# Optimization experiments

Hardware: AMD Instinct MI355X
Metric: run time of the kernel (lower is better)

Reference implementation:

```python
"""One layer of a hybrid decoder trunk (Hymba-style parallel head groups).

Per layer:
  h  = RMSNorm(x)
  [diff-attn q/k/v | retention q/k/v/gate] = h @ W_in   (one combined projection)
  A  = differential attention (4 heads, ALiBi, causal) -> per-head RMSNorm * (1 - lambda_init)
  R  = multi-scale retention (4 heads, chunkwise recurrent, causal) -> per-head RMSNorm * swish(gate)
  x  = x + concat(A, R) @ W_o
  x  = x + CrossAttn(RMSNorm(x), RMSNorm(mem))   (4 heads over 256 memory tokens)
  x  = x + SwiGLU(RMSNorm(x))
out = RMSNorm_final(x)

Inputs: x (BATCH, SEQ, D_MODEL), mem (BATCH, 256, D_MODEL), per-layer weights stacked on a
leading DEPTH axis. Output: (BATCH, SEQ, D_MODEL).
"""
import math
import jax, jax.numpy as jnp
from jax import lax
import numpy as np

D_MODEL = 2048
BATCH = 4
SEQ = 2048
DEPTH = 1

MEM_LEN = 256
DA_HEADS = 4
DA_HEAD_DIM = 128
DA_V_DIM = 2 * DA_HEAD_DIM
RET_HEADS = 4
RET_QK_DIM = 128
RET_V_DIM = 256
MIX_WIDTH = DA_HEADS * DA_V_DIM + RET_HEADS * RET_V_DIM
COL_SIZES = (
    DA_HEADS * 2 * DA_HEAD_DIM,
    DA_HEADS * 2 * DA_HEAD_DIM,
    DA_HEADS * DA_V_DIM,
    RET_HEADS * RET_QK_DIM,
    RET_HEADS * RET_QK_DIM,
    RET_HEADS * RET_V_DIM,
    RET_HEADS * RET_V_DIM,
)
IN_COLS = sum(COL_SIZES)
XATTN_HEADS = 4
XATTN_HEAD_DIM = D_MODEL // XATTN_HEADS
D_FF = ((8 * D_MODEL + 3 * 256 - 1) // (3 * 256)) * 256
BLOCK = 128
CHUNK = 128
NORM_EPS = 1e-6
NEG_INF = -1e30


def rmsnorm(x, g=None, eps=NORM_EPS):
    x32 = x.astype(jnp.float32)
    y = x32 * lax.rsqrt(jnp.mean(x32 * x32, axis=-1, keepdims=True) + eps)
    if g is not None:
        y = y * g.astype(jnp.float32)
    return y.astype(x.dtype)


def alibi_slopes(n_heads):
    return jnp.asarray(2.0 ** (-8.0 * np.arange(1, n_heads + 1) / n_heads), dtype=jnp.float32)


def retention_log_gammas(n_heads):
    return jnp.asarray(np.log(1.0 - 2.0 ** (-5.0 - np.arange(n_heads))), dtype=jnp.float32)


def split_cols(p):
    out, start = [], 0
    for size in COL_SIZES:
        out.append(p[..., start:start + size])
        start += size
    return out


def diff_attention(q, k, v, lam, slopes):
    """q, k: (B,S,H,2,d); v: (B,S,H,2d); causal, ALiBi on both maps. -> (B,S,H,2d)"""
    b, s, h, _, d = q.shape
    nb = s // BLOCK
    scale = d ** -0.5
    qb = q.reshape(b, nb, BLOCK, h, 2, d).transpose(1, 0, 2, 3, 4, 5)
    kpos = jnp.arange(s)
    lam32 = lam.astype(jnp.float32)

    def one_block(args):
        qi, i = args
        qpos = i * BLOCK + jnp.arange(BLOCK)
        sc = jnp.einsum('bqhcd,bkhcd->bhcqk', qi, k).astype(jnp.float32) * scale
        dist = (qpos[:, None] - kpos[None, :]).astype(jnp.float32)
        bias = -slopes[:, None, None, None] * dist
        sc = jnp.where(dist >= 0, sc + bias, NEG_INF)
        p = jax.nn.softmax(sc, axis=-1)
        a = p[:, :, 0] - lam32 * p[:, :, 1]
        return jnp.einsum('bhqk,bkhe->bqhe', a.astype(v.dtype), v)

    out = lax.map(one_block, (qb, jnp.arange(nb)))
    return out.transpose(1, 0, 2, 3, 4).reshape(b, s, h, v.shape[-1])


def retention(q, k, v, log_gamma):
    """Chunkwise-recurrent multi-scale retention. q,k: (B,S,H,dk); v: (B,S,H,dv) -> (B,S,H,dv)"""
    b, s, h, dk = q.shape
    dv = v.shape[-1]
    n = s // CHUNK
    f32 = jnp.float32
    qc = q.astype(f32).reshape(b, n, CHUNK, h, dk).transpose(1, 0, 2, 3, 4)
    kc = (k.astype(f32) * dk ** -0.5).reshape(b, n, CHUNK, h, dk).transpose(1, 0, 2, 3, 4)
    vc = v.astype(f32).reshape(b, n, CHUNK, h, dv).transpose(1, 0, 2, 3, 4)
    idx = jnp.arange(CHUNK, dtype=f32)
    diff = idx[:, None] - idx[None, :]
    intra = jnp.where(diff >= 0, jnp.exp(log_gamma[:, None, None] * jnp.maximum(diff, 0.0)), 0.0)
    q_decay = jnp.exp(log_gamma[None, :] * (idx[:, None] + 1.0))[None, :, :, None]
    k_decay = jnp.exp(log_gamma[None, :] * (CHUNK - 1.0 - idx[:, None]))[None, :, :, None]
    chunk_decay = jnp.exp(log_gamma * CHUNK)[None, :, None, None]

    def step(state, inp):
        qi, ki, vi = inp
        scores = jnp.einsum('bihd,bjhd->bhij', qi, ki) * intra
        inner = jnp.einsum('bhij,bjhe->bihe', scores, vi)
        cross = jnp.einsum('bihd,bhde->bihe', qi, state) * q_decay
        new_state = state * chunk_decay + jnp.einsum('bjhd,bjhe->bhde', ki * k_decay, vi)
        return new_state, inner + cross

    state0 = jnp.zeros((b, h, dk, dv), f32)
    _, out = lax.scan(step, state0, (qc, kc, vc))
    return out.transpose(1, 0, 2, 3, 4).reshape(b, s, h, dv).astype(q.dtype)


def setup_inputs(seed: int = 0) -> dict:
    key = jax.random.key(seed)
    ks = jax.random.split(key, 24)
    f32 = jnp.float32

    def w(k, shape, fan_in):
        return jax.random.normal(k, shape, f32) * fan_in ** -0.5

    def gain(k, shape):
        return 1.0 + 0.02 * jax.random.normal(k, shape, f32)

    return {
        "x": jax.random.normal(ks[0], (BATCH, SEQ, D_MODEL), f32),
        "mem": jax.random.normal(ks[1], (BATCH, MEM_LEN, D_MODEL), f32),
        "norm_mix_g": gain(ks[2], (DEPTH, D_MODEL)),
        "w_in": w(ks[3], (DEPTH, D_MODEL, IN_COLS), D_MODEL),
        "lambda_q1": 0.1 * jax.random.normal(ks[4], (DEPTH, DA_HEAD_DIM), f32),
        "lambda_k1": 0.1 * jax.random.normal(ks[5], (DEPTH, DA_HEAD_DIM), f32),
        "lambda_q2": 0.1 * jax.random.normal(ks[6], (DEPTH, DA_HEAD_DIM), f32),
        "lambda_k2": 0.1 * jax.random.normal(ks[7], (DEPTH, DA_HEAD_DIM), f32),
        "da_subln_g": gain(ks[8], (DEPTH, DA_V_DIM)),
        "w_o": w(ks[9], (DEPTH, MIX_WIDTH, D_MODEL), MIX_WIDTH),
        "norm_x_g": gain(ks[10], (DEPTH, D_MODEL)),
        "norm_mem_g": gain(ks[11], (DEPTH, D_MODEL)),
        "w_xq": w(ks[12], (DEPTH, D_MODEL, D_MODEL), D_MODEL),
        "w_xk": w(ks[13], (DEPTH, D_MODEL, D_MODEL), D_MODEL),
        "w_xv": w(ks[14], (DEPTH, D_MODEL, D_MODEL), D_MODEL),
        "w_xo": w(ks[15], (DEPTH, D_MODEL, D_MODEL), D_MODEL),
        "norm_ffn_g": gain(ks[16], (DEPTH, D_MODEL)),
        "w_gate": w(ks[17], (DEPTH, D_MODEL, D_FF), D_MODEL),
        "w_up": w(ks[18], (DEPTH, D_MODEL, D_FF), D_MODEL),
        "w_down": w(ks[19], (DEPTH, D_FF, D_MODEL), D_FF),
        "norm_f_g": gain(ks[20], (D_MODEL,)),
    }


def reference(x, mem, norm_mix_g, w_in, lambda_q1, lambda_k1, lambda_q2, lambda_k2,
              da_subln_g, w_o, norm_x_g, norm_mem_g, w_xq, w_xk, w_xv, w_xo,
              norm_ffn_g, w_gate, w_up, w_down, norm_f_g):
    b, s, _ = x.shape
    slopes = alibi_slopes(DA_HEADS)
    log_gamma = retention_log_gammas(RET_HEADS)
    for l in range(DEPTH):
        lam_init = 0.8 - 0.6 * math.exp(-0.3 * l)
        h = rmsnorm(x, norm_mix_g[l])
        proj = h @ w_in[l]
        dq, dk, dv, rq, rk, rv, rg = split_cols(proj)
        lam = (jnp.exp(jnp.sum(lambda_q1[l] * lambda_k1[l]))
               - jnp.exp(jnp.sum(lambda_q2[l] * lambda_k2[l])) + lam_init)
        da = diff_attention(dq.reshape(b, s, DA_HEADS, 2, DA_HEAD_DIM),
                            dk.reshape(b, s, DA_HEADS, 2, DA_HEAD_DIM),
                            dv.reshape(b, s, DA_HEADS, DA_V_DIM), lam, slopes)
        da = rmsnorm(da, da_subln_g[l]) * (1.0 - lam_init)
        ret = retention(rq.reshape(b, s, RET_HEADS, RET_QK_DIM),
                        rk.reshape(b, s, RET_HEADS, RET_QK_DIM),
                        rv.reshape(b, s, RET_HEADS, RET_V_DIM), log_gamma)
        ret = rmsnorm(ret).reshape(b, s, RET_HEADS * RET_V_DIM) * jax.nn.silu(rg)
        mixed = jnp.concatenate([da.reshape(b, s, DA_HEADS * DA_V_DIM), ret], axis=-1)
        x = x + mixed @ w_o[l]
        hx = rmsnorm(x, norm_x_g[l])
        hm = rmsnorm(mem, norm_mem_g[l])
        xq = (hx @ w_xq[l]).reshape(b, s, XATTN_HEADS, XATTN_HEAD_DIM)
        xk = (hm @ w_xk[l]).reshape(b, MEM_LEN, XATTN_HEADS, XATTN_HEAD_DIM)
        xv = (hm @ w_xv[l]).reshape(b, MEM_LEN, XATTN_HEADS, XATTN_HEAD_DIM)
        sc = jnp.einsum('bqhd,bkhd->bhqk', xq, xk).astype(jnp.float32) * XATTN_HEAD_DIM ** -0.5
        p = jax.nn.softmax(sc, axis=-1).astype(x.dtype)
        xo = jnp.einsum('bhqk,bkhd->bqhd', p, xv).reshape(b, s, D_MODEL)
        x = x + xo @ w_xo[l]
        hf = rmsnorm(x, norm_ffn_g[l])
        x = x + (jax.nn.silu(hf @ w_gate[l]) * (hf @ w_up[l])) @ w_down[l]
    return rmsnorm(x, norm_f_g)
```

## Files before the change

### kernel.hip

```cpp
#include <hip/hip_runtime.h>
#include <cstdio>
#include <cstdint>
namespace pg8 {
#define PG8_LAS __attribute__((address_space(3)))
typedef unsigned short bf16_t;
typedef short bf16x8 __attribute__((ext_vector_type(8)));
typedef float f32x4 __attribute__((ext_vector_type(4)));
typedef unsigned u32x4 __attribute__((ext_vector_type(4)));
constexpr int BM = 256, BK = 64, HALF = 128, HTB = HALF * BK * 2  , STAGE_BYTES = 8 * HTB, NXCD = 8, WGM = 8;

__host__ __device__ __forceinline__ int lds_byte(int r, int c) { const int st = (r >> 4) * 2 + (c >> 5), rr = r & 15, cc = c & 31, ob = rr * 64 + cc * 2; return st * 1024 + (ob ^ (((ob >> 9) & 1) << 5)); }
__host__ __device__ __forceinline__ void stage_rc(int b, int& R, int& C) { const int st = b / 1024, sb = b % 1024, swz = sb ^ (((sb >> 9) & 1) << 5); R = (st >> 1) * 16 + swz / 64; C = (st & 1) * 32 + (swz % 64) / 2; }
__host__ __device__ __forceinline__ int perm32(int rho) { const int n = rho >> 4, i = rho & 15; return 8 * (i >> 2) + 4 * n + (i & 3); }

struct Unit { int pm, pn; };
struct Gemm { const bf16_t* A; const bf16_t* Bt; int M, N, K; };

struct StaticOrder {
    int nM, nN, nwg, G, c;
    __host__ __device__ void init(int M, int N, int G_, int c_) { nM = M / BM; nN = N / BM; nwg = nM * nN; G = G_; c = c_; }
    __host__ __device__ bool next(int i, Unit& u) const {
        const long L = (long)i * G + c; if (L >= nwg) return false;
        int wgid = (int)L; { const int q = nwg / NXCD, r = nwg % NXCD, xcd = wgid % NXCD, off = wgid / NXCD; wgid = (xcd < r ? xcd * (q + 1) : r * (q + 1) + (xcd - r) * q) + off; }
        const int nig = WGM * nN, gid = wgid / nig, fm = gid * WGM, gsz = (nM - fm) < WGM ? (nM - fm) : WGM;
// ... 85 lines not shown

template <bool BASE_F32> struct EpiResB {
    static constexpr bool PERM = true, AFTER_DRAIN = false;
    const float* basef; const bf16_t* baseb; bf16_t* xo; float* ssq; int ldc;
    __device__ __forceinline__ void operator()(const f32x4 (&acc)[2][2][4][2], const Unit& u, int wr, int wc, int fr, int fq) const {
        const int row0 = u.pm * BM + wr * 64 + fr, col0 = u.pn * BM + wc * 32 + 8 * fq;
#pragma unroll
        for (int ai = 0; ai < 2; ++ai)
#pragma unroll
            for (int m = 0; m < 4; ++m) { const int row = row0 + ai * HALF + m * 16; const size_t off = (size_t)row * ldc + col0; float s = 0.f;
#pragma unroll
                for (int bj = 0; bj < 2; ++bj) { const size_t o2 = off + bj * HALF; f32x4 b0, b1;
                    if (BASE_F32) { b0 = *(const f32x4*)(basef + o2); b1 = *(const f32x4*)(basef + o2 + 4); }
                    else { const u32x4 w = *(const u32x4*)(baseb + o2);
                        b0 = (f32x4){__uint_as_float(w.x << 16), __uint_as_float(w.x & 0xffff0000u), __uint_as_float(w.y << 16), __uint_as_float(w.y & 0xffff0000u)};
                        b1 = (f32x4){__uint_as_float(w.z << 16), __uint_as_float(w.z & 0xffff0000u), __uint_as_float(w.w << 16), __uint_as_float(w.w & 0xffff0000u)}; }
                    const f32x4 v0 = b0 + acc[ai][bj][m][0], v1 = b1 + acc[ai][bj][m][1];
                    s += ((v0[0] * v0[0] + v0[1] * v0[1]) + (v0[2] * v0[2] + v0[3] * v0[3])) + ((v1[0] * v1[0] + v1[1] * v1[1]) + (v1[2] * v1[2] + v1[3] * v1[3]));
                    u32x4 w; w.x = cvt_pk_bf16(v0[0], v0[1]); w.y = cvt_pk_bf16(v0[2], v0[3]); w.z = cvt_pk_bf16(v1[0], v1[1]); w.w = cvt_pk_bf16(v1[2], v1[3]);
                    *(u32x4*)(xo + o2) = w; }
                s += __int_as_float(__builtin_amdgcn_ds_swizzle(__float_as_int(s), (16 << 10) | 0x1f)); { auto rr = __builtin_amdgcn_permlane32_swap(__float_as_uint(s), __float_as_uint(s), false, false); s = __uint_as_float(rr[0]) + __uint_as_float(rr[1]); }
                if (fq == 0) atomicAdd(ssq + row, s);
                if (m & 1) asm volatile("" ::: "memory"); }
    }
};
template <class Epi, class Sched, bool ALIGN_EPI = false, bool SP2 = false>
__device__ __forceinline__ void gemm_phase(PG8_LAS unsigned char* lds, const Gemm g, const Sched& S, const Epi& E, const int wave_id) {
    int lane_; asm volatile("v_mbcnt_lo_u32_b32 %0, -1, 0\n\tv_mbcnt_hi_u32_b32 %0, -1, %0" : "=v"(lane_)); const int tid_ = wave_id * 64 + lane_;
    const int tid = tid_, wid = wave_id, lane = tid & 63, wr = wid >> 2, wc = wid & 3, fr = lane & 15, fq = lane >> 4;
    const int K = g.K, nt = K / BK;
    unsigned voffA[2], voffB[2];
#pragma unroll
    for (int i = 0; i < 2; ++i) { int R, C; stage_rc(tid * 16 + i * 8192, R, C); const int Rb = Epi::PERM ? ((R & ~31) + perm32(R & 31)) : R;
        voffA[i] = (unsigned)(R * K + C) * 2u; voffB[i] = (unsigned)(Rb * K + C) * 2u; }
    const size_t kstep = (size_t)(BK * 2);
    const size_t hstep = (size_t)HALF * K * 2;
    const size_t tstep = 2 * hstep;
    const unsigned ldsw = (unsigned)wid * 1024u;
    const int aoff = lds_byte(wr * 64 + fr, fq * 8), boff = lds_byte(wc * 32 + fr, fq * 8);
#define PG8_SA(b, h) (((b) * 2 + (h)) * HTB)
#define PG8_SB(b, h) ((4 + (b) * 2 + (h)) * HTB)
#define PG8_STAGE(bufoff, gbase, voff) do { _Pragma("unroll") for (int _i = 0; _i < 2; ++_i) \
        __builtin_amdgcn_global_load_lds((const unsigned*)((const char*)(gbase) + (voff)[_i]), (PG8_LAS unsigned*)(lds + (bufoff) + ldsw + _i * 8192), 16, 0, 0); } while (0)
#define PG8_LDA(dst, b, h) do { _Pragma("unroll") for (int m = 0; m < 4; ++m) _Pragma("unroll") for (int k = 0; k < 2; ++k) dst[m][k] = *(const PG8_LAS bf16x8*)(lds + PG8_SA(b, h) + aoff + m * 2048 + k * 1024); } while (0)
#define PG8_LDB(dst, b, h) do { _Pragma("unroll") for (int n = 0; n < 2; ++n) _Pragma("unroll") for (int k = 0; k < 2; ++k) dst[n][k] = *(const PG8_LAS bf16x8*)(lds + PG8_SB(b, h) + boff + n * 2048 + k * 1024); } while (0)
#define PG8_MMA(ai, bj, At, Bt) do { __builtin_amdgcn_s_setprio(1); _Pragma("unroll") for (int m = 0; m < 4; ++m) _Pragma("unroll") for (int n = 0; n < 2; ++n) _Pragma("unroll") for (int k = 0; k < 2; ++k) \
// ... 324 lines not shown
    for (int j = 0; j < MEMLEN; ++j) { const float a = as[j]; const v4u w = *(const v4u*)(vb + (size_t)j * 4096);
        o[0] += a * bflo(w.x); o[1] += a * bfhi(w.x); o[2] += a * bflo(w.y); o[3] += a * bfhi(w.y); o[4] += a * bflo(w.z); o[5] += a * bfhi(w.z); o[6] += a * bflo(w.w); o[7] += a * bfhi(w.w); }
    v4u w; w.x = pk2(o[0], o[1]); w.y = pk2(o[2], o[3]); w.z = pk2(o[4], o[5]); w.w = pk2(o[6], o[7]);
    *(v4u*)(XO + rowq + 8 * lane) = w;
    LDS_WAIT(); asm volatile("" ::: "memory");
}


namespace att {
typedef short bf16x8 __attribute__((ext_vector_type(8)));
typedef short s16x4 __attribute__((ext_vector_type(4)));
typedef float f32x16 __attribute__((ext_vector_type(16)));
typedef unsigned u32x4 __attribute__((ext_vector_type(4)));
#define ATT_SBAR() __builtin_amdgcn_sched_barrier(0)
__device__ __forceinline__ int crow(int r, int hi) { return (r & 3) + 8 * (r >> 2) + 4 * hi; }
__device__ __forceinline__ unsigned cvtpk(float lo, float hi) { unsigned r; asm volatile("v_cvt_pk_bf16_f32 %0, %1, %2" : "=v"(r) : "v"(lo), "v"(hi)); return r; }
#define ATT_KSWZ(row, colB) ((row) * 256 + ((colB) ^ (((row) & 7) << 4)))
__device__ __forceinline__ int v_rd_base(int lane) { return ((lane & 3) << 3) | (((lane >> 2) & 3) << 6) | (((lane >> 4) & 1) << 5) | (((lane >> 5) & 1) << 8); }
__device__ __forceinline__ s16x4 vtr(const LAS unsigned char* p) { return __builtin_bit_cast(s16x4, __builtin_amdgcn_ds_read_tr16_b64_v4i16((LAS s16x4*)p)); }
#define ATT_PK4(P, BASE, OUT) do { unsigned a0_ = att::cvtpk(P[BASE + 0], P[BASE + 1]), a1_ = att::cvtpk(P[BASE + 2], P[BASE + 3]);   \
    unsigned b0_ = att::cvtpk(P[BASE + 4], P[BASE + 5]), b1_ = att::cvtpk(P[BASE + 6], P[BASE + 7]);                              \
    auto r0_ = __builtin_amdgcn_permlane32_swap(a0_, b0_, false, false); auto r1_ = __builtin_amdgcn_permlane32_swap(a1_, b1_, false, false); \
    att::u32x4 w_ = {r0_[0], r1_[0], r0_[1], r1_[1]}; OUT = __builtin_bit_cast(att::bf16x8, w_); } while (0)
__device__ __forceinline__ void glds16(const void* gsrc, LAS unsigned char* lds_dst) { __builtin_amdgcn_global_load_lds((const unsigned*)gsrc, (LAS unsigned*)lds_dst, 16, 0, 0); }
__device__ __forceinline__ void k_src(int n, int L, int& row, int& chunk) { row = 4 * n + (L >> 4); chunk = (L & 15) ^ (row & 7); }
template <int NCB> __device__ __forceinline__ void v_src(int n, int L, int& key, int& col) {
    const int off = n * 1024 + 16 * L, s = off >> 9, within = off & 511, kk7 = within >> 6, col8 = (within & 63) >> 1;
    const int kk = ((s / NCB) << 3) | kk7; key = (kk & ~0xC) | ((kk & 4) << 1) | ((kk & 8) >> 1); col = (s % NCB) * 32 + col8;
}
__device__ __forceinline__ float halfmax(float m) { auto rr = __builtin_amdgcn_permlane32_swap(__float_as_uint(m), __float_as_uint(m), false, false); return fmaxf(__uint_as_float(rr[0]), __uint_as_float(rr[1])); }
__device__ __forceinline__ float halfsum(float m) { auto rr = __builtin_amdgcn_permlane32_swap(__float_as_uint(m), __float_as_uint(m), false, false); return __uint_as_float(rr[0]) + __uint_as_float(rr[1]); }

__device__ __forceinline__ void stage_voffs(int lane, unsigned pitch, unsigned& vk0, unsigned& vk1, unsigned& vv) {
    vk0 = (unsigned)(lane >> 4) * pitch + (unsigned)(((lane & 15) ^ ((lane >> 4) & 7)) * 16);
    vk1 = (unsigned)(lane >> 4) * pitch + (unsigned)(((lane & 15) ^ ((4 + (lane >> 4)) & 7)) * 16);
    vv = (unsigned)(((lane >> 4) & 1) * 8 + ((lane >> 2) & 3)) * pitch + (unsigned)(((lane >> 5) * 32 + 8 * (lane & 3)) * 2);
}
__device__ __forceinline__ void xattn_stage(LAS unsigned char* buf, const bf16* XKV, int b, int h, int c, int wid, unsigned vk0, unsigned vk1, unsigned vv) {
    const char* base = (const char*)(XKV + (size_t)(b * MEMLEN) * 4096 + h * 512);
    if (c < 4) {
#pragma unroll
        for (int t = 0; t < 8; ++t) glds16(base + (size_t)((32 * wid + 4 * t) * 8192 + c * 256) + ((t & 1) ? vk1 : vk0), buf + (wid * 8 + t) * 1024);
    } else {
#pragma unroll
        for (int t = 0; t < 8; ++t) glds16(base + (size_t)((32 * wid + 16 * (t >> 2) + 4 * ((t >> 1) & 1)) * 8192 + (2048 + (c - 4) * 128 + 64 * (t & 1)) * 2) + vv, buf + (wid * 8 + t) * 1024);
    }
// ... 36 lines not shown
        for (int r = 0; r < 16; ++r) mx = fmaxf(mx, p[kb][r]);
    mx = halfmax(mx);
    const float mC = -mx * C; float sum = 0.f;
#pragma unroll
    for (int kb = 0; kb < 8; ++kb)
#pragma unroll
        for (int r = 0; r < 16; ++r) { p[kb][r] = __builtin_amdgcn_exp2f(fmaf(p[kb][r], C, mC)); sum += p[kb][r]; }
    sum = halfsum(sum);
    const float inv = 1.0f / sum;
    bf16x8 pa[16];
#pragma unroll
    for (int kb = 0; kb < 8; ++kb) {
#pragma unroll
        for (int r = 0; r < 16; ++r) p[kb][r] *= inv;
        ATT_PK4(p[kb], 0, pa[2 * kb]); ATT_PK4(p[kb], 8, pa[2 * kb + 1]);
    }
    const int vb = v_rd_base(lane);
#pragma unroll 1
    for (int c = 4; c < 8; ++c) {
        LAS unsigned char* cur = L + (c & 1) * 65536; LAS unsigned char* nxt = L + ((c + 1) & 1) * 65536;
        if (c < 7) xattn_stage(nxt, XKV, b, h, c + 1, wid, vk0, vk1, vv);
        f32x16 o[4];
#pragma unroll
        for (int d0 = 0; d0 < 4; ++d0) { o[d0] = f32x16{};
#pragma unroll
            for (int ks = 0; ks < 16; ++ks) {
                const s16x4 lo = vtr(cur + vb + d0 * 512 + ks * 4096), hh = vtr(cur + vb + d0 * 512 + ks * 4096 + 2048);
                const bf16x8 vf = {lo[0], lo[1], lo[2], lo[3], hh[0], hh[1], hh[2], hh[3]};
                o[d0] = __builtin_amdgcn_mfma_f32_32x32x16_bf16(pa[ks], vf, o[d0], 0, 0, 0); } }
        bf16* Ow = XO + row0 * DM + h * 512 + (c - 4) * 128 + r32;
#pragma unroll
        for (int r = 0; r < 16; ++r)
#pragma unroll
            for (int d0 = 0; d0 < 4; ++d0) Ow[(size_t)crow(r, hi) * DM + d0 * 32] = (bf16)f2bf(o[d0][r]);
        asm volatile("s_waitcnt vmcnt(0)" ::: "memory"); __syncthreads();
    }
}

template <int MODE> __device__ __forceinline__ void causal_stage(LAS unsigned char* buf, const bf16* PROJ, int b, int h, int j, int wid, unsigned vk0, unsigned vk1, unsigned vv) {
    const char* base = (const char*)(PROJ + (size_t)(b * SEQ + 64 * j) * INC);
#pragma unroll
    for (int t = 0; t < 2; ++t) { const int n = 2 * wid + t; const size_t ro = (size_t)(8 * wid + 4 * t) * (INC * 2); const unsigned vk = t ? vk1 : vk0;
        if (MODE == 0) { glds16(base + ro + (1024 + h * 256) * 2 + vk, buf + n * 1024); glds16(base + ro + (1024 + h * 256 + 128) * 2 + vk, buf + 16384 + n * 1024); }
        else glds16(base + ro + (3584 + h * 128) * 2 + vk, buf + n * 1024); }
#pragma unroll
    for (int t = 0; t < 4; ++t) { const int n = 4 * wid + t;
        glds16(base + (size_t)((wid >> 1) * 16 + (wid & 1) * 4) * (INC * 2) + ((MODE == 0 ? 2048 : 4096) + h * 256 + 64 * t) * 2 + vv, buf + (MODE == 0 ? 32768 : 16384) + n * 1024); }
}
template <int MODE> __device__ __forceinline__ void causal_unit(LAS unsigned char* L, const bf16* PROJ, bf16* MIX, const float* subg, float lam, int b, int h, int i, const int wid) {
    constexpr int TILE_BYTES = MODE == 0 ? 65536 : 49152, V_OFF = MODE == 0 ? 32768 : 16384;
    constexpr float NEG = -1.0e30f, LOG2E = 1.4426950408889634f, C = 0.08838834764831845f * LOG2E;
    const int lane = lane_id_fresh();
    const int r32 = lane & 31, hi = lane >> 5;
    const int w4 = MODE == 0 ? (wid & 3) : wid, comp = MODE == 0 ? (wid >> 2) : 0;
    const int R0 = (MODE == 0 ? 128 : 256) * i + 32 * w4, NT = (MODE == 0 ? 2 : 4) * (i + 1), qpos = R0 + r32;
    const bf16* Qw = PROJ + (size_t)(b * SEQ + qpos) * INC + (MODE == 0 ? h * 256 + comp * 128 : 3072 + h * 128) + hi * 8;
    bf16x8 qr[8];
#pragma unroll
    for (int d0 = 0; d0 < 8; ++d0) qr[d0] = *(const bf16x8*)(Qw + d0 * 16);
    const float slope2 = __uint_as_float(__builtin_amdgcn_readfirstlane(__float_as_uint(MODE == 0 ? __builtin_amdgcn_exp2f(-2.0f * (float)(h + 1)) * LOG2E : -__builtin_amdgcn_logf(1.0f - __builtin_amdgcn_exp2f(-5.0f - (float)h)))));
    float m = NEG, l = 0.f; f32x16 o[8];
#pragma unroll
    for (int d0 = 0; d0 < 8; ++d0) o[d0] = f32x16{};
    LAS float* al = (LAS float*)(L + 131072 + 256 * wid); LAS float* li = al + 32;
    const int vb = v_rd_base(lane);
    unsigned vk0, vk1, vv; stage_voffs(lane, (unsigned)(INC * 2), vk0, vk1, vv);
    causal_stage<MODE>(L, PROJ, b, h, 0, wid, vk0, vk1, vv);
    asm volatile("s_waitcnt vmcnt(0)" ::: "memory"); __syncthreads();
#pragma unroll 1
    for (int j = 0; j < NT; ++j) {
        LAS unsigned char* cur = L + (j & 1) * TILE_BYTES; LAS unsigned char* nxt = L + ((j + 1) & 1) * TILE_BYTES;
        if (j + 1 < NT) causal_stage<MODE>(nxt, PROJ, b, h, j + 1, wid, vk0, vk1, vv);
        const LAS unsigned char* Kt = cur + comp * 16384; const LAS unsigned char* Vt = cur + V_OFF + vb;
#pragma unroll
        for (int hf = 0; hf < 2; ++hf) {
            const int k0 = 64 * j + 32 * hf;
            if (k0 <= R0 + 31) {
                f32x16 p = f32x16{};
                int kx = (r32 & 7) << 4; asm volatile("" : "+v"(kx));
                const LAS unsigned char* Kr = Kt + (32 * hf + r32) * 256;
#pragma unroll
                for (int d0 = 0; d0 < 8; ++d0) { const int cb = (d0 * 16 + hi * 8) * 2;
                    const bf16x8 kf = *(const LAS bf16x8*)(Kr + (cb ^ kx));
                    p = __builtin_amdgcn_mfma_f32_32x32x16_bf16(kf, qr[d0], p, 0, 0, 0); }
                const bool diag = k0 + 31 > R0;
                const float tb = slope2 * (float)(k0 + 4 * hi - qpos);
                if (MODE == 0) {
#pragma unroll
                    for (int r = 0; r < 16; ++r) p[r] = fmaf(p[r], C, tb + slope2 * (float)((r & 3) + 8 * (r >> 2)));
                    if (diag) {
#pragma unroll
                        for (int r = 0; r < 16; ++r) if (k0 + crow(r, hi) > qpos) p[r] = NEG;
                    }
                    float pmax = p[0];
#pragma unroll
                    for (int r = 1; r < 16; ++r) pmax = fmaxf(pmax, p[r]);
                    pmax = halfmax(pmax);
                    const float mn = fmaxf(m, pmax), alpha = __builtin_amdgcn_exp2f(m - mn); m = mn;
                    float ps = 0.f;
#pragma unroll
                    for (int r = 0; r < 16; ++r) { p[r] = __builtin_amdgcn_exp2f(p[r] - mn); ps += p[r]; }
                    l = l * alpha + ps;
                    if (__any(alpha < 1.0f)) {
                        if (hi == 0) al[r32] = alpha;
                        asm volatile("s_waitcnt lgkmcnt(0)" ::: "memory");
#pragma unroll
                        for (int r = 0; r < 16; ++r) { const float a = al[crow(r, hi)];
#pragma unroll
                            for (int d0 = 0; d0 < 8; ++d0) o[d0][r] *= a; }
                    }
                } else {
#pragma unroll
                    for (int r = 0; r < 16; ++r) p[r] = p[r] * 0.08838834764831845f * __builtin_amdgcn_exp2f(tb + slope2 * (float)((r & 3) + 8 * (r >> 2)));
                    if (diag) {
#pragma unroll
                        for (int r = 0; r < 16; ++r) if (k0 + crow(r, hi) > qpos) p[r] = 0.f;
                    }
                }
                bf16x8 pa0, pa1;
                ATT_PK4(p, 0, pa0); ATT_PK4(p, 8, pa1);
#pragma unroll
                for (int d0 = 0; d0 < 8; ++d0) {
#define ATT_VF(ks) ({ const s16x4 lo_ = vtr(Vt + d0 * 512 + (ks) * 8192), hh_ = vtr(Vt + d0 * 512 + (ks) * 8192 + 4096); (bf16x8){lo_[0], lo_[1], lo_[2], lo_[3], hh_[0], hh_[1], hh_[2], hh_[3]}; })
                    const bf16x8 v0 = ATT_VF(2 * hf), v1 = ATT_VF(2 * hf + 1);
#undef ATT_VF
                    o[d0] = __builtin_amdgcn_mfma_f32_32x32x16_bf16(pa0, v0, o[d0], 0, 0, 0);
                    o[d0] = __builtin_amdgcn_mfma_f32_32x32x16_bf16(pa1, v1, o[d0], 0, 0, 0); }
            }
        }
        asm volatile("s_waitcnt vmcnt(0)" ::: "memory"); __syncthreads();
    }
    float sc[16];
    if (MODE == 0) {
        l = halfsum(l);
        float lamv = lam; asm volatile("" : "+v"(lamv));
        if (hi == 0) li[r32] = (comp == 0 ? 1.0f : lamv + 0.2f) / l;
        asm volatile("s_waitcnt lgkmcnt(0)" ::: "memory");
#pragma unroll
        for (int r = 0; r < 16; ++r) sc[r] = li[crow(r, hi)];
        LAS float* EX = (LAS float*)L + (size_t)(w4 * 32) * 256 + r32;
        if (comp == 1) {
#pragma unroll
            for (int r = 0; r < 16; ++r)
#pragma unroll
                for (int d0 = 0; d0 < 8; ++d0) EX[crow(r, hi) * 256 + d0 * 32] = o[d0][r] * sc[r];
        }
        asm volatile("s_waitcnt lgkmcnt(0)" ::: "memory"); __syncthreads();
        if (comp == 0) {
#pragma unroll
            for (int r = 0; r < 16; ++r)
#pragma unroll
                for (int d0 = 0; d0 < 8; ++d0) o[d0][r] = o[d0][r] * sc[r] - EX[crow(r, hi) * 256 + d0 * 32];
        }
    }
    if (MODE == 1 || comp == 0) {
#pragma unroll
        for (int r = 0; r < 16; ++r) { float s = 0.f;
#pragma unroll
            for (int d0 = 0; d0 < 8; ++d0) s += o[d0][r] * o[d0][r];
            s += swz_xor<1>(s); s += swz_xor<2>(s); s += swz_xor<4>(s); s += swz_xor<8>(s); s += swz_xor<16>(s);
            sc[r] = (MODE == 0 ? 0.8f : 1.0f) / sqrtf(s * (1.0f / 256.0f) + NORM_EPS); }
        const size_t orow = (size_t)(b * SEQ + R0);
        if (MODE == 0) {
            float g[8];
#pragma unroll
            for (int d0 = 0; d0 < 8; ++d0) g[d0] = subg[d0 * 32 + r32];
            bf16* Ow = MIX + orow * DM + h * 256 + r32;
#pragma unroll
            for (int r = 0; r < 16; ++r)
#pragma unroll
                for (int d0 = 0; d0 < 8; ++d0) Ow[(size_t)crow(r, hi) * DM + d0 * 32] = (bf16)f2bf(o[d0][r] * sc[r] * g[d0]);
        } else {
            bf16* Ow = MIX + orow * DM + 1024 + h * 256 + r32; const bf16* Gw = PROJ + orow * INC + 5120 + h * 256 + r32;
#pragma unroll
            for (int r = 0; r < 16; ++r)
#pragma unroll
                for (int d0 = 0; d0 < 8; ++d0) { const float gt = bf2f(Gw[(size_t)crow(r, hi) * INC + d0 * 32]);
                    Ow[(size_t)crow(r, hi) * DM + d0 * 32] = (bf16)f2bf(o[d0][r] * sc[r] * (gt * __builtin_amdgcn_rcpf(1.0f + __builtin_amdgcn_exp2f(-LOG2E * gt)))); }
        }
    }
}
__device__ __forceinline__ int p2_class(int k) { const unsigned long long T0 = 0x3d509b2aeb635cfULL, T1 = 0x403110e44994d4ULL; return (int)(((k < 12 ? T0 : T1) >> (5 * (k < 12 ? k : k - 12))) & 31ULL); }
}
#ifndef PROBE_P1
#define PROBE_P1 1
#endif
#ifndef PROBE_P3
#define PROBE_P3 1
#endif
#ifndef PROBE_P0
#define PROBE_P0 1
#endif
#ifndef PROBE_P2
#define PROBE_P2 1
#endif
#ifndef PROBE_P4
#define PROBE_P4 1
#endif
#ifndef PROBE_P5
#define PROBE_P5 1
#endif
#ifndef PROBE_P7
#define PROBE_P7 1
#endif
struct Args { const float* in[21]; float* out; unsigned char* ws; };
__global__ void __launch_bounds__(NWAVES * 64, 2) mega_fwd(Args args) {
// ... 19 lines not shown

    for (int rep_ = 0; rep_ < PROBE_P0; ++rep_) {
        LAS float* scr = (LAS float*)(L + RING_OFF + wave * 16384);
        const int lane = MY_LANE(), tid = wave * 64 + lane;
        constexpr int I_IN = (DM / 64) * (INC / 32), I_SQ = (DM / 64) * (DM / 32), I_FF = (DM / 64) * (DFF / 32), I_DN = (DFF / 64) * (DM / 32);
        constexpr int NITEMS = I_IN + 5 * I_SQ;
        for (int it = gw; it < NITEMS; it += NGW) {
            int r = it;
            if (r < I_IN) { p0_transpose_item(args.in[3], DM, INC, Win_t, 0, 0, nullptr, scr, r, lane); continue; } r -= I_IN;
            if (r < I_SQ) { p0_transpose_item(args.in[9], DM, DM, Wo_t, 0, 0, nullptr, scr, r, lane); continue; } r -= I_SQ;
            if (r < I_SQ) { p0_transpose_item(args.in[12], DM, DM, Wxq_t, 0, 0, args.in[10], scr, r, lane); continue; } r -= I_SQ;
            if (r < I_SQ) { p0_transpose_item(args.in[13], DM, DM, Wxkv_t, 0, 0, nullptr, scr, r, lane); continue; } r -= I_SQ;
            if (r < I_SQ) { p0_transpose_item(args.in[14], DM, DM, Wxkv_t, 0, DM, nullptr, scr, r, lane); continue; } r -= I_SQ;
            p0_transpose_item(args.in[15], DM, DM, Wxo_t, 0, 0, nullptr, scr, r, lane);
        }
        for (int m = gw; m < MTOK; m += NGW) rms_row_to_bf16(x + (size_t)m * DM, args.in[2], XB + (size_t)m * DM, lane);
        for (int m = gw; m < MMEM; m += NGW) rms_row_to_bf16(mem + (size_t)m * DM, args.in[11], HM + (size_t)m * DM, lane);
        for (int i = bx * (NWAVES * 64) + tid; i < 3 * MTOK; i += G * NWAVES * 64) ssq1[i] = 0.f;
    }
    xcd_barrier(bar);

    for (int rep_ = 0; rep_ < PROBE_P1; ++rep_) {
        pg8::Gemm g{XB, Win_t, MTOK, INC, DM}; pg8::StaticOrder S; S.init(MTOK, INC, G, bx);
        pg8::EpiBf16 E{PROJ, INC};
        pg8::gemm_phase<pg8::EpiBf16, pg8::StaticOrder, true, true>(L + RING_OFF, g, S, E, wave);
    }
    xcd_barrier(bar);

    {
        float lam;
        { int l2 = MY_LANE(); asm volatile("" : "+v"(l2));
          const float a1 = args.in[4][l2] * args.in[5][l2] + args.in[4][l2 + 64] * args.in[5][l2 + 64];
          const float a2 = args.in[6][l2] * args.in[7][l2] + args.in[6][l2 + 64] * args.in[7][l2 + 64];
          lam = __uint_as_float(__builtin_amdgcn_readfirstlane(__float_as_uint(__expf(wave_sum(a1)) - __expf(wave_sum(a2))))); }
        for (int rep_ = 0; rep_ < PROBE_P2; ++rep_)
        for (;;) {
            __syncthreads();
            unsigned qa = MISC_OFF; asm volatile("" : "+v"(qa));
            if (wave == 0 && MY_LANE() == 0) *(volatile LAS unsigned*)(L + qa) = __hip_atomic_fetch_add((unsigned*)(ctl + CW_Q + 64 * rep_), 1u, __ATOMIC_RELAXED, __HIP_MEMORY_SCOPE_AGENT);
            __syncthreads();
            const int u0 = __builtin_amdgcn_readfirstlane((int)*(volatile LAS unsigned*)(L + qa));
            if (u0 >= 64 + 384) break;
            if (u0 < 64) {
                pg8::Gemm g{HM, Wxkv_t, MMEM, 2 * DM, DM}; pg8::OneUnit S{u0 & 3, u0 >> 2};
                pg8::EpiBf16 E{XKV, 2 * DM};
                pg8::gemm_phase<pg8::EpiBf16, pg8::OneUnit, true, true>(L + RING_OFF, g, S, E, wave);
                continue;
            }
            const int u = u0 - 64;
            const int cls = att::p2_class(u >> 4), bh = u & 15;
            if (cls < 16) att::causal_unit<0>(L, PROJ, MIX, args.in[8], lam, bh >> 2, bh & 3, cls, wave);
            else att::causal_unit<1>(L, PROJ, MIX, nullptr, 0.f, bh >> 2, bh & 3, cls - 16, wave);
        }
    }
    xcd_barrier(bar);

    for (int rep_ = 0; rep_ < PROBE_P3; ++rep_) {
        pg8::Gemm g{MIX, Wo_t, MTOK, DM, DM}; pg8::StaticOrder S; S.init(MTOK, DM, G, bx);
        pg8::EpiResB<true> E{x, nullptr, XB, rep_ == 0 ? ssq1 : ssq1 + 3 * MTOK, DM};
        pg8::gemm_phase<pg8::EpiResB<true>, pg8::StaticOrder, true, true>(L + RING_OFF, g, S, E, wave);
    }
    xcd_barrier(bar);

    for (int rep_ = 0; rep_ < PROBE_P4; ++rep_) {
        pg8::Gemm g{XB, Wxq_t, MTOK, DM, DM}; pg8::StaticOrder S; S.init(MTOK, DM, G, bx);
        pg8::EpiScaleBf16 E{XQ, DM, ssq1};
        pg8::gemm_phase<pg8::EpiScaleBf16, pg8::StaticOrder, true, true>(L + RING_OFF, g, S, E, wave);
    }
    xcd_barrier(bar);

    {
        for (int rep_ = 0; rep_ < PROBE_P5; ++rep_)
        if ((vcu & 1) == 0) { const int u = vcu >> 1, bh = u >> 3; att::xattn_unit(L, XQ, XKV, XO, bh >> 2, bh & 3, u & 7, wave); }
        else {
            LAS float* scr = (LAS float*)(L + RING_OFF + wave * 16384); const int lane = MY_LANE();
// ... 63 lines not shown
```

Before: 1.107 ms.

## Tile projection output per head, software-pipeline attention LDS reads, per-XCD work queues

The input-projection GEMM now writes its output in a per-column-tile (256-wide) contiguous layout, so each head's Q/K/V rows are dense 512-byte strips. The attention stage loads are rewritten to use that layout, and a prefetch touch of future tiles is added. QK and PV inner loops are unrolled into explicit LDS-read/MFMA pipelines with manual lgkmcnt waits. Output stores go through LDS to make global writes coalesced, and the ALiBi bias is folded into the exp2 argument. The phase-2 dynamic queue is split per XCD so each XCD works on its own batch/head pairs. Probe macros are also added. This touches many interacting pieces at once, and the per-XCD split could unbalance the load.

Result: faster. 1.076 ms (-2.8%).

```diff
diff --git a/kernel.hip b/kernel.hip
--- a/kernel.hip
+++ b/kernel.hip
@@ -131,6 +131,23 @@
                 s += __int_as_float(__builtin_amdgcn_ds_swizzle(__float_as_int(s), (16 << 10) | 0x1f)); { auto rr = __builtin_amdgcn_permlane32_swap(__float_as_uint(s), __float_as_uint(s), false, false); s = __uint_as_float(rr[0]) + __uint_as_float(rr[1]); }
                 if (fq == 0) atomicAdd(ssq + row, s);
                 if (m & 1) asm volatile("" ::: "memory"); }
+    }
+};
+
+struct EpiBf16Tiled {
+    static constexpr bool PERM = true, AFTER_DRAIN = false;
+    bf16_t* O; int M;
+    __device__ __forceinline__ void operator()(const f32x4 (&acc)[2][2][4][2], const Unit& u, int wr, int wc, int fr, int fq) const {
+        const int row0 = u.pm * BM + wr * 64 + fr, col0 = wc * 32 + 8 * fq;
+        bf16_t* tb = O + (size_t)u.pn * ((size_t)M * BM);
+#pragma unroll
+        for (int ai = 0; ai < 2; ++ai)
+#pragma unroll
+            for (int m = 0; m < 4; ++m) { bf16_t* rowp = tb + (size_t)(row0 + ai * HALF + m * 16) * BM + col0;
+#pragma unroll
+                for (int bj = 0; bj < 2; ++bj) { const f32x4 v0 = acc[ai][bj][m][0], v1 = acc[ai][bj][m][1];
+                    u32x4 w; w.x = cvt_pk_bf16(v0[0], v0[1]); w.y = cvt_pk_bf16(v0[2], v0[3]); w.z = cvt_pk_bf16(v1[0], v1[1]); w.w = cvt_pk_bf16(v1[2], v1[3]);
+                    *(u32x4*)(rowp + bj * HALF) = w; } }
     }
 };
 template <class Epi, class Sched, bool ALIGN_EPI = false, bool SP2 = false>
@@ -501,6 +518,38 @@
     unsigned b0_ = att::cvtpk(P[BASE + 4], P[BASE + 5]), b1_ = att::cvtpk(P[BASE + 6], P[BASE + 7]);                              \
     auto r0_ = __builtin_amdgcn_permlane32_swap(a0_, b0_, false, false); auto r1_ = __builtin_amdgcn_permlane32_swap(a1_, b1_, false, false); \
     att::u32x4 w_ = {r0_[0], r1_[0], r0_[1], r1_[1]}; OUT = __builtin_bit_cast(att::bf16x8, w_); } while (0)
+template <int OFF> __device__ __forceinline__ s16x4 trr(unsigned a) { s16x4 r; asm volatile("ds_read_b64_tr_b16 %0, %1 offset:%2" : "=v"(r) : "v"(a), "i"(OFF)); return r; }
+__device__ __forceinline__ bf16x8 lds128(unsigned a) { bf16x8 r; asm volatile("ds_read_b128 %0, %1" : "=v"(r) : "v"(a)); return r; }
+#define ATT_LGKM(n) asm volatile("s_waitcnt lgkmcnt(" #n ")" ::: "memory")
+#define ATT_VLOAD4(S, O0, O1, O2, O3, HS) do { S[0] = att::trr<(O0)>(va_); S[1] = att::trr<(O0) + (HS)>(va_); S[2] = att::trr<(O1)>(va_); S[3] = att::trr<(O1) + (HS)>(va_); \
+    S[4] = att::trr<(O2)>(va_); S[5] = att::trr<(O2) + (HS)>(va_); S[6] = att::trr<(O3)>(va_); S[7] = att::trr<(O3) + (HS)>(va_); } while (0)
+#define ATT_VFRAG(S, i) (att::bf16x8){S[2 * (i)][0], S[2 * (i)][1], S[2 * (i)][2], S[2 * (i)][3], S[2 * (i) + 1][0], S[2 * (i) + 1][1], S[2 * (i) + 1][2], S[2 * (i) + 1][3]}
+#define ATT_MMA4(S, OA, PA, OB, PB, OC, PC, OD, PD) do { OA = __builtin_amdgcn_mfma_f32_32x32x16_bf16(PA, ATT_VFRAG(S, 0), OA, 0, 0, 0); OB = __builtin_amdgcn_mfma_f32_32x32x16_bf16(PB, ATT_VFRAG(S, 1), OB, 0, 0, 0); \
+    OC = __builtin_amdgcn_mfma_f32_32x32x16_bf16(PC, ATT_VFRAG(S, 2), OC, 0, 0, 0); OD = __builtin_amdgcn_mfma_f32_32x32x16_bf16(PD, ATT_VFRAG(S, 3), OD, 0, 0, 0); } while (0)
+template <int HF> __device__ __forceinline__ void pv_half(f32x16 (&o)[8], const bf16x8 pa0, const bf16x8 pa1, const unsigned va_) {
+    s16x4 A[8], B[8];
+#define ATT_G(S, G) ATT_VLOAD4(S, (2 * (G)) * 512 + (2 * HF) * 8192, (2 * (G)) * 512 + (2 * HF + 1) * 8192, (2 * (G) + 1) * 512 + (2 * HF) * 8192, (2 * (G) + 1) * 512 + (2 * HF + 1) * 8192, 4096)
+#define ATT_M(S, G) ATT_MMA4(S, o[2 * (G)], pa0, o[2 * (G)], pa1, o[2 * (G) + 1], pa0, o[2 * (G) + 1], pa1)
+    ATT_G(A, 0);
+    ATT_G(B, 1); ATT_LGKM(8); ATT_SBAR(); ATT_M(A, 0); ATT_SBAR();
+    ATT_G(A, 2); ATT_LGKM(8); ATT_SBAR(); ATT_M(B, 1); ATT_SBAR();
+    ATT_G(B, 3); ATT_LGKM(8); ATT_SBAR(); ATT_M(A, 2); ATT_SBAR();
+    ATT_LGKM(0); ATT_SBAR(); ATT_M(B, 3);
+#undef ATT_G
+#undef ATT_M
+}
+template <int D0> __device__ __forceinline__ void pv_x(f32x16& o, const bf16x8 (&pa)[16], const unsigned va_) {
+    s16x4 A[8], B[8];
+#define ATT_G(S, Q) ATT_VLOAD4(S, D0 * 512 + (4 * (Q)) * 4096, D0 * 512 + (4 * (Q) + 1) * 4096, D0 * 512 + (4 * (Q) + 2) * 4096, D0 * 512 + (4 * (Q) + 3) * 4096, 2048)
+#define ATT_M(S, Q) ATT_MMA4(S, o, pa[4 * (Q)], o, pa[4 * (Q) + 1], o, pa[4 * (Q) + 2], o, pa[4 * (Q) + 3])
+    ATT_G(A, 0);
+    ATT_G(B, 1); ATT_LGKM(8); ATT_SBAR(); ATT_M(A, 0); ATT_SBAR();
+    ATT_G(A, 2); ATT_LGKM(8); ATT_SBAR(); ATT_M(B, 1); ATT_SBAR();
+    ATT_G(B, 3); ATT_LGKM(8); ATT_SBAR(); ATT_M(A, 2); ATT_SBAR();
+    ATT_LGKM(0); ATT_SBAR(); ATT_M(B, 3);
+#undef ATT_G
+#undef ATT_M
+}
 __device__ __forceinline__ void glds16(const void* gsrc, LAS unsigned char* lds_dst) { __builtin_amdgcn_global_load_lds((const unsigned*)gsrc, (LAS unsigned*)lds_dst, 16, 0, 0); }
 __device__ __forceinline__ void k_src(int n, int L, int& row, int& chunk) { row = 4 * n + (L >> 4); chunk = (L & 15) ^ (row & 7); }
 template <int NCB> __device__ __forceinline__ void v_src(int n, int L, int& key, int& col) {
@@ -583,30 +632,35 @@
         if (c < 7) xattn_stage(nxt, XKV, b, h, c + 1, wid, vk0, vk1, vv);
         f32x16 o[4];
 #pragma unroll
-        for (int d0 = 0; d0 < 4; ++d0) { o[d0] = f32x16{};
-#pragma unroll
-            for (int ks = 0; ks < 16; ++ks) {
-                const s16x4 lo = vtr(cur + vb + d0 * 512 + ks * 4096), hh = vtr(cur + vb + d0 * 512 + ks * 4096 + 2048);
-                const bf16x8 vf = {lo[0], lo[1], lo[2], lo[3], hh[0], hh[1], hh[2], hh[3]};
-                o[d0] = __builtin_amdgcn_mfma_f32_32x32x16_bf16(pa[ks], vf, o[d0], 0, 0, 0); } }
-        bf16* Ow = XO + row0 * DM + h * 512 + (c - 4) * 128 + r32;
-#pragma unroll
-        for (int r = 0; r < 16; ++r)
-#pragma unroll
-            for (int d0 = 0; d0 < 4; ++d0) Ow[(size_t)crow(r, hi) * DM + d0 * 32] = (bf16)f2bf(o[d0][r]);
+        for (int d0 = 0; d0 < 4; ++d0) o[d0] = f32x16{};
+        { const unsigned va_ = (unsigned)(size_t)(cur + vb); pv_x<0>(o[0], pa, va_); pv_x<1>(o[1], pa, va_); pv_x<2>(o[2], pa, va_); pv_x<3>(o[3], pa, va_); }
+        { LAS unsigned short* st = (LAS unsigned short*)(L + 131072 + wid * 1024);
+          bf16* Ow = XO + row0 * DM + h * 512 + (c - 4) * 128;
+#pragma unroll
+          for (int d0 = 0; d0 < 4; ++d0)
+#pragma unroll
+              for (int rh = 0; rh < 2; ++rh) {
+#pragma unroll
+                  for (int r = 0; r < 8; ++r) st[(crow(8 * rh + r, hi) & 15) * 32 + r32] = (unsigned short)f2bf(o[d0][8 * rh + r]);
+                  asm volatile("s_waitcnt lgkmcnt(0)" ::: "memory");
+                  const u32x4 w = *(const LAS u32x4*)(st + (lane >> 2) * 32 + (lane & 3) * 8);
+                  *(u32x4*)(Ow + (size_t)(16 * rh + (lane >> 2)) * DM + d0 * 32 + (lane & 3) * 8) = w;
+                  asm volatile("s_waitcnt lgkmcnt(0)" ::: "memory"); } }
         asm volatile("s_waitcnt vmcnt(0)" ::: "memory"); __syncthreads();
     }
 }
 
 template <int MODE> __device__ __forceinline__ void causal_stage(LAS unsigned char* buf, const bf16* PROJ, int b, int h, int j, int wid, unsigned vk0, unsigned vk1, unsigned vv) {
-    const char* base = (const char*)(PROJ + (size_t)(b * SEQ + 64 * j) * INC);
-#pragma unroll
-    for (int t = 0; t < 2; ++t) { const int n = 2 * wid + t; const size_t ro = (size_t)(8 * wid + 4 * t) * (INC * 2); const unsigned vk = t ? vk1 : vk0;
-        if (MODE == 0) { glds16(base + ro + (1024 + h * 256) * 2 + vk, buf + n * 1024); glds16(base + ro + (1024 + h * 256 + 128) * 2 + vk, buf + 16384 + n * 1024); }
-        else glds16(base + ro + (3584 + h * 128) * 2 + vk, buf + n * 1024); }
+    const size_t rowb = (size_t)(b * SEQ + 64 * j) * 512;
+    const char* kbase = (const char*)PROJ + (size_t)(MODE == 0 ? 4 + h : 14 + (h >> 1)) * ((size_t)MTOK * 512) + rowb + (MODE == 0 ? 0 : (h & 1) * 256);
+    const char* vbase = (const char*)PROJ + (size_t)(MODE == 0 ? 8 + h : 16 + h) * ((size_t)MTOK * 512) + rowb;
+#pragma unroll
+    for (int t = 0; t < 2; ++t) { const int n = 2 * wid + t; const size_t ro = (size_t)(8 * wid + 4 * t) * 512; const unsigned vk = t ? vk1 : vk0;
+        if (MODE == 0) { glds16(kbase + ro + vk, buf + n * 1024); glds16(kbase + ro + 256 + vk, buf + 16384 + n * 1024); }
+        else glds16(kbase + ro + vk, buf + n * 1024); }
 #pragma unroll
     for (int t = 0; t < 4; ++t) { const int n = 4 * wid + t;
-        glds16(base + (size_t)((wid >> 1) * 16 + (wid & 1) * 4) * (INC * 2) + ((MODE == 0 ? 2048 : 4096) + h * 256 + 64 * t) * 2 + vv, buf + (MODE == 0 ? 32768 : 16384) + n * 1024); }
+        glds16(vbase + (size_t)((wid >> 1) * 16 + (wid & 1) * 4) * 512 + (64 * t) * 2 + vv, buf + (MODE == 0 ? 32768 : 16384) + n * 1024); }
 }
 template <int MODE> __device__ __forceinline__ void causal_unit(LAS unsigned char* L, const bf16* PROJ, bf16* MIX, const float* subg, float lam, int b, int h, int i, const int wid) {
     constexpr int TILE_BYTES = MODE == 0 ? 65536 : 49152, V_OFF = MODE == 0 ? 32768 : 16384;
@@ -615,7 +669,7 @@
     const int r32 = lane & 31, hi = lane >> 5;
     const int w4 = MODE == 0 ? (wid & 3) : wid, comp = MODE == 0 ? (wid >> 2) : 0;
     const int R0 = (MODE == 0 ? 128 : 256) * i + 32 * w4, NT = (MODE == 0 ? 2 : 4) * (i + 1), qpos = R0 + r32;
-    const bf16* Qw = PROJ + (size_t)(b * SEQ + qpos) * INC + (MODE == 0 ? h * 256 + comp * 128 : 3072 + h * 128) + hi * 8;
+    const bf16* Qw = PROJ + (size_t)(MODE == 0 ? h : 12 + (h >> 1)) * ((size_t)MTOK * 256) + (size_t)(b * SEQ + qpos) * 256 + (MODE == 0 ? comp * 128 : (h & 1) * 128) + hi * 8;
     bf16x8 qr[8];
 #pragma unroll
     for (int d0 = 0; d0 < 8; ++d0) qr[d0] = *(const bf16x8*)(Qw + d0 * 16);
@@ -625,13 +679,20 @@
     for (int d0 = 0; d0 < 8; ++d0) o[d0] = f32x16{};
     LAS float* al = (LAS float*)(L + 131072 + 256 * wid); LAS float* li = al + 32;
     const int vb = v_rd_base(lane);
-    unsigned vk0, vk1, vv; stage_voffs(lane, (unsigned)(INC * 2), vk0, vk1, vv);
+    unsigned vk0, vk1, vv; stage_voffs(lane, 512u, vk0, vk1, vv);
     causal_stage<MODE>(L, PROJ, b, h, 0, wid, vk0, vk1, vv);
+    unsigned pf_ = 0u;
     asm volatile("s_waitcnt vmcnt(0)" ::: "memory"); __syncthreads();
 #pragma unroll 1
     for (int j = 0; j < NT; ++j) {
         LAS unsigned char* cur = L + (j & 1) * TILE_BYTES; LAS unsigned char* nxt = L + ((j + 1) & 1) * TILE_BYTES;
         if (j + 1 < NT) causal_stage<MODE>(nxt, PROJ, b, h, j + 1, wid, vk0, vk1, vv);
+        { const int jp = (j + 3 < NT) ? j + 3 : NT - 1;
+          const char* pa = (const char*)PROJ + (size_t)(b * SEQ + 64 * jp) * 512 + (size_t)(wid * 64 + lane) * 128;
+          const char* pk = pa + (size_t)(MODE == 0 ? 4 + h : 14 + (h >> 1)) * ((size_t)MTOK * 512);
+          const char* pv = pa + (size_t)(MODE == 0 ? 8 + h : 16 + h) * ((size_t)MTOK * 512);
+          const char* pp = (wid < 4) ? pk : pv - 32768;
+          asm volatile("global_load_dword %0, %1, off" : "=v"(pf_) : "v"(pp) : "memory"); }
         const LAS unsigned char* Kt = cur + comp * 16384; const LAS unsigned char* Vt = cur + V_OFF + vb;
 #pragma unroll
         for (int hf = 0; hf < 2; ++hf) {
@@ -640,15 +701,21 @@
                 f32x16 p = f32x16{};
                 int kx = (r32 & 7) << 4; asm volatile("" : "+v"(kx));
                 const LAS unsigned char* Kr = Kt + (32 * hf + r32) * 256;
-#pragma unroll
-                for (int d0 = 0; d0 < 8; ++d0) { const int cb = (d0 * 16 + hi * 8) * 2;
-                    const bf16x8 kf = *(const LAS bf16x8*)(Kr + (cb ^ kx));
-                    p = __builtin_amdgcn_mfma_f32_32x32x16_bf16(kf, qr[d0], p, 0, 0, 0); }
+#define ATT_KADDR(d0) ((unsigned)(size_t)(Kr + ((((d0) * 16 + hi * 8) * 2) ^ kx)))
+#define ATT_QK(d0, kfrag) p = __builtin_amdgcn_mfma_f32_32x32x16_bf16(kfrag, qr[d0], p, 0, 0, 0)
+                { bf16x8 ka = lds128(ATT_KADDR(0)), kb = lds128(ATT_KADDR(1)), kc = lds128(ATT_KADDR(2)), kd = lds128(ATT_KADDR(3));
+                  ATT_LGKM(2); ATT_SBAR(); ATT_QK(0, ka); ATT_QK(1, kb); ATT_SBAR();
+                  ka = lds128(ATT_KADDR(4)); kb = lds128(ATT_KADDR(5));
+                  ATT_LGKM(2); ATT_SBAR(); ATT_QK(2, kc); ATT_QK(3, kd); ATT_SBAR();
+                  kc = lds128(ATT_KADDR(6)); kd = lds128(ATT_KADDR(7));
+                  ATT_LGKM(2); ATT_SBAR(); ATT_QK(4, ka); ATT_QK(5, kb); ATT_SBAR();
+                  ATT_LGKM(0); ATT_SBAR(); ATT_QK(6, kc); ATT_QK(7, kd); }
+#undef ATT_KADDR
+#undef ATT_QK
                 const bool diag = k0 + 31 > R0;
-                const float tb = slope2 * (float)(k0 + 4 * hi - qpos);
+                float s2 = slope2; asm volatile("" : "+v"(s2));
+                const float tb = s2 * (float)(k0 + 4 * hi - qpos);
                 if (MODE == 0) {
-#pragma unroll
-                    for (int r = 0; r < 16; ++r) p[r] = fmaf(p[r], C, tb + slope2 * (float)((r & 3) + 8 * (r >> 2)));
                     if (diag) {
 #pragma unroll
                         for (int r = 0; r < 16; ++r) if (k0 + crow(r, hi) > qpos) p[r] = NEG;
@@ -657,10 +724,10 @@
 #pragma unroll
                     for (int r = 1; r < 16; ++r) pmax = fmaxf(pmax, p[r]);
                     pmax = halfmax(pmax);
-                    const float mn = fmaxf(m, pmax), alpha = __builtin_amdgcn_exp2f(m - mn); m = mn;
+                    const float mn = fmaxf(m, pmax), alpha = __builtin_amdgcn_exp2f((m - mn) * C); m = mn;
                     float ps = 0.f;
 #pragma unroll
-                    for (int r = 0; r < 16; ++r) { p[r] = __builtin_amdgcn_exp2f(p[r] - mn); ps += p[r]; }
+                    for (int r = 0; r < 16; ++r) { p[r] = __builtin_amdgcn_exp2f(fmaf(p[r] - mn, C, fmaf(s2, (float)((r & 3) + 8 * (r >> 2)), tb))); ps += p[r]; }
                     l = l * alpha + ps;
                     if (__any(alpha < 1.0f)) {
                         if (hi == 0) al[r32] = alpha;
@@ -672,7 +739,7 @@
                     }
                 } else {
 #pragma unroll
-                    for (int r = 0; r < 16; ++r) p[r] = p[r] * 0.08838834764831845f * __builtin_amdgcn_exp2f(tb + slope2 * (float)((r & 3) + 8 * (r >> 2)));
+                    for (int r = 0; r < 16; ++r) p[r] = p[r] * 0.08838834764831845f * __builtin_amdgcn_exp2f(fmaf(s2, (float)((r & 3) + 8 * (r >> 2)), tb));
                     if (diag) {
 #pragma unroll
                         for (int r = 0; r < 16; ++r) if (k0 + crow(r, hi) > qpos) p[r] = 0.f;
@@ -680,17 +747,12 @@
                 }
                 bf16x8 pa0, pa1;
                 ATT_PK4(p, 0, pa0); ATT_PK4(p, 8, pa1);
-#pragma unroll
-                for (int d0 = 0; d0 < 8; ++d0) {
-#define ATT_VF(ks) ({ const s16x4 lo_ = vtr(Vt + d0 * 512 + (ks) * 8192), hh_ = vtr(Vt + d0 * 512 + (ks) * 8192 + 4096); (bf16x8){lo_[0], lo_[1], lo_[2], lo_[3], hh_[0], hh_[1], hh_[2], hh_[3]}; })
-                    const bf16x8 v0 = ATT_VF(2 * hf), v1 = ATT_VF(2 * hf + 1);
-#undef ATT_VF
-                    o[d0] = __builtin_amdgcn_mfma_f32_32x32x16_bf16(pa0, v0, o[d0], 0, 0, 0);
-                    o[d0] = __builtin_amdgcn_mfma_f32_32x32x16_bf16(pa1, v1, o[d0], 0, 0, 0); }
+                if (hf == 0) pv_half<0>(o, pa0, pa1, (unsigned)(size_t)Vt); else pv_half<1>(o, pa0, pa1, (unsigned)(size_t)Vt);
             }
         }
-        asm volatile("s_waitcnt vmcnt(0)" ::: "memory"); __syncthreads();
-    }
+        asm volatile("s_waitcnt vmcnt(1)" : "+v"(pf_) :: "memory"); __syncthreads();
+    }
+    asm volatile("s_waitcnt vmcnt(0)" : "+v"(pf_) :: "memory");
     float sc[16];
     if (MODE == 0) {
         l = halfsum(l);
@@ -722,27 +784,46 @@
             s += swz_xor<1>(s); s += swz_xor<2>(s); s += swz_xor<4>(s); s += swz_xor<8>(s); s += swz_xor<16>(s);
             sc[r] = (MODE == 0 ? 0.8f : 1.0f) / sqrtf(s * (1.0f / 256.0f) + NORM_EPS); }
         const size_t orow = (size_t)(b * SEQ + R0);
+        LAS unsigned short* st = (LAS unsigned short*)(L + (MODE == 0 ? w4 * 32768 : wid * 16384));
         if (MODE == 0) {
             float g[8];
 #pragma unroll
             for (int d0 = 0; d0 < 8; ++d0) g[d0] = subg[d0 * 32 + r32];
-            bf16* Ow = MIX + orow * DM + h * 256 + r32;
 #pragma unroll
             for (int r = 0; r < 16; ++r)
 #pragma unroll
-                for (int d0 = 0; d0 < 8; ++d0) Ow[(size_t)crow(r, hi) * DM + d0 * 32] = (bf16)f2bf(o[d0][r] * sc[r] * g[d0]);
+                for (int d0 = 0; d0 < 8; ++d0) st[crow(r, hi) * 256 + d0 * 32 + r32] = (unsigned short)f2bf(o[d0][r] * sc[r] * g[d0]);
         } else {
-            bf16* Ow = MIX + orow * DM + 1024 + h * 256 + r32; const bf16* Gw = PROJ + orow * INC + 5120 + h * 256 + r32;
+            const bf16* Gw = PROJ + (size_t)(20 + h) * ((size_t)MTOK * 256) + orow * 256;
+#pragma unroll
+            for (int t = 0; t < 16; ++t) { const int idx = t * 64 + lane, row = idx >> 5, c = idx & 31; *(LAS u32x4*)(st + row * 256 + c * 8) = *(const u32x4*)(Gw + (size_t)row * 256 + c * 8); }
+            asm volatile("s_waitcnt lgkmcnt(0)" ::: "memory");
 #pragma unroll
             for (int r = 0; r < 16; ++r)
 #pragma unroll
-                for (int d0 = 0; d0 < 8; ++d0) { const float gt = bf2f(Gw[(size_t)crow(r, hi) * INC + d0 * 32]);
-                    Ow[(size_t)crow(r, hi) * DM + d0 * 32] = (bf16)f2bf(o[d0][r] * sc[r] * (gt * __builtin_amdgcn_rcpf(1.0f + __builtin_amdgcn_exp2f(-LOG2E * gt)))); }
-        }
+                for (int d0 = 0; d0 < 8; ++d0) { LAS unsigned short* e = st + crow(r, hi) * 256 + d0 * 32 + r32; const float gt = bf2f(*e);
+                    *e = (unsigned short)f2bf(o[d0][r] * sc[r] * (gt * __builtin_amdgcn_rcpf(1.0f + __builtin_amdgcn_exp2f(-LOG2E * gt)))); }
+        }
+        asm volatile("s_waitcnt lgkmcnt(0)" ::: "memory");
+        bf16* Ow = MIX + orow * DM + (MODE == 0 ? 0 : 1024) + h * 256;
+#pragma unroll
+        for (int t = 0; t < 16; ++t) { const int idx = t * 64 + lane, row = idx >> 5, c = idx & 31; *(u32x4*)(Ow + (size_t)row * DM + c * 8) = *(const LAS u32x4*)(st + row * 256 + c * 8); }
     }
 }
 __device__ __forceinline__ int p2_class(int k) { const unsigned long long T0 = 0x3d509b2aeb635cfULL, T1 = 0x403110e44994d4ULL; return (int)(((k < 12 ? T0 : T1) >> (5 * (k < 12 ? k : k - 12))) & 31ULL); }
 }
+#ifndef PROBE_XKV
+#define PROBE_XKV 1
+#endif
+#ifndef PROBE_DACLS
+#define PROBE_DACLS -1
+#endif
+#ifndef PROBE_DA
+#define PROBE_DA 1
+#endif
+#ifndef PROBE_RET
+#define PROBE_RET 1
+#endif
 #ifndef PROBE_P1
 #define PROBE_P1 1
 #endif
@@ -808,8 +889,8 @@
 
     for (int rep_ = 0; rep_ < PROBE_P1; ++rep_) {
         pg8::Gemm g{XB, Win_t, MTOK, INC, DM}; pg8::StaticOrder S; S.init(MTOK, INC, G, bx);
-        pg8::EpiBf16 E{PROJ, INC};
-        pg8::gemm_phase<pg8::EpiBf16, pg8::StaticOrder, true, true>(L + RING_OFF, g, S, E, wave);
+        pg8::EpiBf16Tiled E{PROJ, MTOK};
+        pg8::gemm_phase<pg8::EpiBf16Tiled, pg8::StaticOrder, true, true>(L + RING_OFF, g, S, E, wave);
     }
     xcd_barrier(bar);
 
@@ -819,24 +900,29 @@
           const float a1 = args.in[4][l2] * args.in[5][l2] + args.in[4][l2 + 64] * args.in[5][l2 + 64];
           const float a2 = args.in[6][l2] * args.in[7][l2] + args.in[6][l2 + 64] * args.in[7][l2 + 64];
           lam = __uint_as_float(__builtin_amdgcn_readfirstlane(__float_as_uint(__expf(wave_sum(a1)) - __expf(wave_sum(a2))))); }
+        const int xg_ = (int)(xb_xcc_id() & 7u);
         for (int rep_ = 0; rep_ < PROBE_P2; ++rep_)
         for (;;) {
+#ifdef PROBE_HALF
+            if (bx & 8) break;
+#endif
             __syncthreads();
             unsigned qa = MISC_OFF; asm volatile("" : "+v"(qa));
-            if (wave == 0 && MY_LANE() == 0) *(volatile LAS unsigned*)(L + qa) = __hip_atomic_fetch_add((unsigned*)(ctl + CW_Q + 64 * rep_), 1u, __ATOMIC_RELAXED, __HIP_MEMORY_SCOPE_AGENT);
+            if (wave == 0 && MY_LANE() == 0) *(volatile LAS unsigned*)(L + qa) = __hip_atomic_fetch_add((unsigned*)(ctl + CW_Q + 1024 * rep_ + 64 * xg_), 1u, __ATOMIC_RELAXED, __HIP_MEMORY_SCOPE_AGENT);
             __syncthreads();
-            const int u0 = __builtin_amdgcn_readfirstlane((int)*(volatile LAS unsigned*)(L + qa));
-            if (u0 >= 64 + 384) break;
-            if (u0 < 64) {
+            const int q0 = __builtin_amdgcn_readfirstlane((int)*(volatile LAS unsigned*)(L + qa));
+            if (q0 >= 8 + 48) break;
+            if (q0 < 8) {
+                const int u0 = xg_ * 8 + q0;
                 pg8::Gemm g{HM, Wxkv_t, MMEM, 2 * DM, DM}; pg8::OneUnit S{u0 & 3, u0 >> 2};
                 pg8::EpiBf16 E{XKV, 2 * DM};
-                pg8::gemm_phase<pg8::EpiBf16, pg8::OneUnit, true, true>(L + RING_OFF, g, S, E, wave);
+                for (int r3_ = 0; r3_ < PROBE_XKV; ++r3_) pg8::gemm_phase<pg8::EpiBf16, pg8::OneUnit, true, true>(L + RING_OFF, g, S, E, wave);
                 continue;
             }
-            const int u = u0 - 64;
-            const int cls = att::p2_class(u >> 4), bh = u & 15;
-            if (cls < 16) att::causal_unit<0>(L, PROJ, MIX, args.in[8], lam, bh >> 2, bh & 3, cls, wave);
-            else att::causal_unit<1>(L, PROJ, MIX, nullptr, 0.f, bh >> 2, bh & 3, cls - 16, wave);
+            const int u = q0 - 8;
+            const int cls = att::p2_class(u >> 1), bh = 2 * xg_ + (u & 1);
+            if (cls < 16) { for (int r2_ = 0; r2_ < ((PROBE_DACLS < 0 || cls == PROBE_DACLS) ? PROBE_DA : 1); ++r2_) { att::causal_unit<0>(L, PROJ, MIX, args.in[8], lam, bh >> 2, bh & 3, cls, wave); if (PROBE_DA > 1) __syncthreads(); } }
+            else { for (int r2_ = 0; r2_ < PROBE_RET; ++r2_) { att::causal_unit<1>(L, PROJ, MIX, nullptr, 0.f, bh >> 2, bh & 3, cls - 16, wave); if (PROBE_RET > 1) __syncthreads(); } }
         }
     }
     xcd_barrier(bar);
```
